# Optimization experiments

Measured on AMD Instinct MI355X. Metric: run time of the kernel, lower is better.

Reference implementation:

```python
import math
import jax, jax.numpy as jnp
from jax import lax

D_MODEL = 2048
BATCH = 4
SEQ = 2048
DEPTH = 4

GDN_HEADS = 8
GDN_HEAD_DIM = 128
GDN_WIDTH = GDN_HEADS * GDN_HEAD_DIM
GDN_CONV = 4
GDN_CHUNK = 64
RWKV_HEAD_DIM = 64
RWKV_HEADS = 16
RWKV_WIDTH = RWKV_HEADS * RWKV_HEAD_DIM
RWKV_DECAY_LORA = 96
RWKV_ICLR_LORA = 96
RWKV_SHIFT_COLS = 3 * RWKV_WIDTH + RWKV_DECAY_LORA + RWKV_ICLR_LORA
RWKV_LN_EPS = 64e-5
S5_GROUP = 16
S5_WIDTH = 1024
S5_GROUPS = S5_WIDTH // S5_GROUP
S5_STATE = 64
N_BRANCH = 3
BRANCH_WIDTH = 1024
NORM_EPS = 1e-6

SPLIT_SIZES = (3 * GDN_WIDTH, GDN_WIDTH, GDN_HEADS, GDN_HEADS,
               RWKV_SHIFT_COLS, RWKV_WIDTH,
               S5_WIDTH, S5_WIDTH,
               N_BRANCH * D_MODEL)
IN_COLS = sum(SPLIT_SIZES)


def _split_cols(t, sizes):
    out, start = [], 0
    for s in sizes:
        out.append(t[..., start:start + s])
        start += s
    return out


def rms_norm(x, w, eps=NORM_EPS):
    xf = x.astype(jnp.float32)
    y = xf * lax.rsqrt(jnp.mean(xf * xf, axis=-1, keepdims=True) + eps)
    return (y * w.astype(jnp.float32)).astype(x.dtype)


def l2_normalize(x, eps=1e-6):
    return x * lax.rsqrt(jnp.sum(x * x, axis=-1, keepdims=True) + eps)


def causal_depthwise_conv(x, w):
    k_width, ch = w.shape
    return lax.conv_general_dilated(x, w[:, None, :].astype(x.dtype), window_strides=(1,),
                                    padding=[(k_width - 1, 0)],
                                    dimension_numbers=('NWC', 'WIO', 'NWC'),
                                    feature_group_count=ch)


def _to_chunks(t, n):
    bsz, _, h = t.shape[:3]
    t = t.reshape((bsz, n, GDN_CHUNK, h) + t.shape[3:])
    return t.transpose((1, 0, 3, 2) + tuple(range(4, t.ndim)))


def gated_delta_rule_chunked(q, k, v, beta, g):
    bsz, seq, h, dk = q.shape
    dv = v.shape[-1]
    n = seq // GDN_CHUNK
    q, k, v, beta, g = (_to_chunks(t, n) for t in (q, k, v, beta, g))
    g_cum = jnp.cumsum(g, axis=-1)
    idx = jnp.arange(GDN_CHUNK)
    strict = idx[:, None] > idx[None, :]
    incl = idx[:, None] >= idx[None, :]
    diff = g_cum[..., :, None] - g_cum[..., None, :]
    decay_strict = jnp.exp(jnp.where(strict, diff, -jnp.inf))
    decay_incl = jnp.exp(jnp.where(incl, diff, -jnp.inf))
    k_beta = k * beta[..., None]
    lower = jnp.einsum('nbhcd,nbhsd->nbhcs', k_beta, k) * decay_strict
    eye = jnp.eye(GDN_CHUNK, dtype=q.dtype)
    t_mat = lax.linalg.triangular_solve(eye + lower, jnp.broadcast_to(eye, lower.shape),
                                        left_side=True, lower=True)
    u = jnp.einsum('nbhcs,nbhse->nbhce', t_mat, v * beta[..., None])
    w = jnp.einsum('nbhcs,nbhsd->nbhcd', t_mat, k_beta * jnp.exp(g_cum)[..., None])
    attn = jnp.einsum('nbhcd,nbhsd->nbhcs', q, k) * decay_incl
    q_dec = q * jnp.exp(g_cum)[..., None]
    g_last = g_cum[..., -1]
    k_dec = k * jnp.exp(g_last[..., None] - g_cum)[..., None]

    def step(state, xs):
        q_i, k_i, u_i, w_i, a_i, gl_i = xs
        v_new = u_i - jnp.einsum('bhcd,bhde->bhce', w_i, state)
        o_i = (jnp.einsum('bhcd,bhde->bhce', q_i, state)
               + jnp.einsum('bhcs,bhse->bhce', a_i, v_new))
        state = state * jnp.exp(gl_i)[..., None, None] + jnp.einsum('bhcd,bhce->bhde', k_i, v_new)
        return state, o_i

    s0 = jnp.zeros((bsz, h, dk, dv), jnp.float32)
    _, o = lax.scan(step, s0, (q_dec, k_dec, u, w, attn, g_last))
    return o.transpose(1, 0, 3, 2, 4).reshape(bsz, seq, h, dv)


def gdn_branch(qkv, z, b_logit, a_logit, conv_w, a_log, dt_bias, norm_w):
    bsz, seq, _ = qkv.shape
    qkv = jax.nn.silu(causal_depthwise_conv(qkv, conv_w)).astype(jnp.float32)
    q, k, v = jnp.split(qkv, 3, axis=-1)
    hs = (bsz, seq, GDN_HEADS, GDN_HEAD_DIM)
    q = l2_normalize(q.reshape(hs)) * (GDN_HEAD_DIM ** -0.5)
    k = l2_normalize(k.reshape(hs))
    v = v.reshape(hs)
    beta = jax.nn.sigmoid(b_logit.astype(jnp.float32))
    g = -jnp.exp(a_log.astype(jnp.float32)) * jax.nn.softplus(
        a_logit.astype(jnp.float32) + dt_bias.astype(jnp.float32))
    o = gated_delta_rule_chunked(q, k, v, beta, g)
    o = rms_norm(o, norm_w) * jax.nn.silu(z.astype(jnp.float32).reshape(hs))
    return o.reshape(bsz, seq, GDN_WIDTH)


def rwkv7_scan(r, w, k, v, kk, a):
    bsz, seq, h, n = r.shape

    def step(state, xs):
        r_t, w_t, k_t, v_t, kk_t, a_t = xs
        sa = jnp.einsum('bhvk,bhk->bhv', state, -kk_t)
        state = (state * w_t[:, :, None, :] + sa[..., None] * (kk_t * a_t)[:, :, None, :]
                 + v_t[..., None] * k_t[:, :, None, :])
        return state, jnp.einsum('bhvk,bhk->bhv', state, r_t)

    xs = tuple(t.transpose(1, 0, 2, 3) for t in (r, w, k, v, kk, a))
    s0 = jnp.zeros((bsz, h, n, n), jnp.float32)
    _, y = lax.scan(step, s0, xs)
    return y.transpose(1, 0, 2, 3)


def rwkv7_branch(feat, z, mu, w0, w_up, a0, a_up, k_k, k_a, r_k, lnx_w, lnx_b):
    bsz, seq, _ = feat.shape
    f32 = jnp.float32
    feat = feat.astype(f32)
    prev = jnp.pad(feat[:, :-1], ((0, 0), (1, 0), (0, 0)))
    feat = feat + (prev - feat) * mu.astype(f32)
    r, k, v, wl, al = _split_cols(feat, (RWKV_WIDTH,) * 3 + (RWKV_DECAY_LORA, RWKV_ICLR_LORA))
    w_pre = w0.astype(f32) + jnp.tanh(wl) @ w_up.astype(f32)
    decay = jnp.exp(-jnp.exp(-jax.nn.softplus(-w_pre) - 0.5))
    a = jax.nn.sigmoid(a0.astype(f32) + al @ a_up.astype(f32))
    hs = (bsz, seq, RWKV_HEADS, RWKV_HEAD_DIM)
    kk = l2_normalize((k * k_k.astype(f32)).reshape(hs))
    k = k * (1.0 + (a - 1.0) * k_a.astype(f32))
    r, k, v, a, decay = (t.reshape(hs) for t in (r, k, v, a, decay))
    y = rwkv7_scan(r, decay, k, v, kk, a)
    mean = jnp.mean(y, axis=-1, keepdims=True)
    var = jnp.mean(jnp.square(y - mean), axis=-1, keepdims=True)
    y = ((y - mean) * lax.rsqrt(var + RWKV_LN_EPS) * lnx_w.astype(f32).reshape(RWKV_HEADS, RWKV_HEAD_DIM)
         + lnx_b.astype(f32).reshape(RWKV_HEADS, RWKV_HEAD_DIM))
    y = y + jnp.sum(r * k * r_k.astype(f32), axis=-1, keepdims=True) * v
    y = y * jax.nn.silu(z.astype(f32).reshape(hs))
    return y.reshape(bsz, seq, RWKV_WIDTH)


def s5_branch(u, z, a_re, a_im, log_dt, b_re, b_im, c_re, c_im, d_skip, glu_w, glu_b):
    bsz, seq, _ = u.shape
    f32 = jnp.float32
    u = u.astype(f32)
    ug = u.reshape(bsz, seq, S5_GROUPS, S5_GROUP)
    a_re, a_im, b_re, b_im, c_re, c_im = (t.astype(f32) for t in (a_re, a_im, b_re, b_im, c_re, c_im))
    dt = jnp.exp(log_dt.astype(f32))[:, None]
    mag = jnp.exp(a_re * dt)
    ab_re, ab_im = mag * jnp.cos(a_im * dt), mag * jnp.sin(a_im * dt)
    den = a_re * a_re + a_im * a_im
    coef_re = ((ab_re - 1.0) * a_re + ab_im * a_im) / den
    coef_im = (ab_im * a_re - (ab_re - 1.0) * a_im) / den
    bb_re = coef_re[..., None] * b_re - coef_im[..., None] * b_im
    bb_im = coef_re[..., None] * b_im + coef_im[..., None] * b_re
    bu_re = jnp.einsum('gpc,blgc->blgp', bb_re, ug)
    bu_im = jnp.einsum('gpc,blgc->blgp', bb_im, ug)
    shp = (1, seq, S5_GROUPS, S5_STATE)
    a_re_t = jnp.broadcast_to(ab_re, shp)
    a_im_t = jnp.broadcast_to(ab_im, shp)

    def combine(e1, e2):
        a1r, a1i, b1r, b1i = e1
        a2r, a2i, b2r, b2i = e2
        return (a1r * a2r - a1i * a2i, a1r * a2i + a1i * a2r,
                a2r * b1r - a2i * b1i + b2r, a2r * b1i + a2i * b1r + b2i)

    _, _, s_re, s_im = lax.associative_scan(combine, (a_re_t, a_im_t, bu_re, bu_im), axis=1)
    y = jnp.einsum('gcp,blgp->blgc', c_re, s_re) - jnp.einsum('gcp,blgp->blgc', c_im, s_im)
    y = y.reshape(bsz, seq, S5_WIDTH) + d_skip.astype(f32) * u
    y = jax.nn.gelu(y)
    y = y * jax.nn.sigmoid(y @ glu_w.astype(f32) + glu_b.astype(f32))
    return y * jax.nn.silu(z.astype(f32))


def setup_inputs(seed: int = 0) -> dict:
    key = jax.random.key(seed)
    ks = iter(jax.random.split(key, 40))
    f32 = jnp.float32

    def nrm(shape, s):
        return s * jax.random.normal(next(ks), shape, f32)

    def unif(shape, lo, hi):
        return jax.random.uniform(next(ks), shape, f32, lo, hi)

    gdn_dt = jnp.exp(unif((DEPTH, GDN_HEADS), math.log(1e-3), math.log(1e-1)))
    return {
        "x": nrm((BATCH, SEQ, D_MODEL), 1.0),
        "norm_w": 1.0 + nrm((DEPTH, D_MODEL), 0.02),
        "w_in": nrm((DEPTH, D_MODEL, IN_COLS), D_MODEL ** -0.5),
        "gdn_conv_w": nrm((DEPTH, GDN_CONV, 3 * GDN_WIDTH), GDN_CONV ** -0.5),
        "gdn_a_log": jnp.log(unif((DEPTH, GDN_HEADS), 1.0, 16.0)),
        "gdn_dt_bias": jnp.log(jnp.expm1(gdn_dt)),
        "gdn_norm_w": 1.0 + nrm((DEPTH, GDN_HEAD_DIM), 0.02),
        "rwkv_mu": unif((DEPTH, RWKV_SHIFT_COLS), 0.0, 1.0),
        "rwkv_w0": unif((DEPTH, RWKV_WIDTH), -6.5, -1.5),
        "rwkv_w_up": nrm((DEPTH, RWKV_DECAY_LORA, RWKV_WIDTH), 0.5 * RWKV_DECAY_LORA ** -0.5),
        "rwkv_a0": nrm((DEPTH, RWKV_WIDTH), 0.1),
        "rwkv_a_up": nrm((DEPTH, RWKV_ICLR_LORA, RWKV_WIDTH), 0.5 * RWKV_ICLR_LORA ** -0.5),
        "rwkv_k_k": 0.85 + nrm((DEPTH, RWKV_WIDTH), 0.05),
        "rwkv_k_a": 1.0 + nrm((DEPTH, RWKV_WIDTH), 0.05),
        "rwkv_r_k": nrm((DEPTH, RWKV_HEADS, RWKV_HEAD_DIM), 0.1),
        "rwkv_lnx_w": 1.0 + nrm((DEPTH, RWKV_WIDTH), 0.02),
        "rwkv_lnx_b": nrm((DEPTH, RWKV_WIDTH), 0.02),
        "s5_a_re": -0.5 + nrm((DEPTH, S5_GROUPS, S5_STATE), 0.01),
        "s5_a_im": jnp.pi * jnp.arange(S5_STATE, dtype=f32)[None, None, :] + nrm((DEPTH, S5_GROUPS, S5_STATE), 0.01),
        "s5_log_dt": unif((DEPTH, S5_GROUPS), math.log(1e-3), math.log(1e-1)),
        "s5_b_re": nrm((DEPTH, S5_GROUPS, S5_STATE, S5_GROUP), (2 * S5_GROUP) ** -0.5),
        "s5_b_im": nrm((DEPTH, S5_GROUPS, S5_STATE, S5_GROUP), (2 * S5_GROUP) ** -0.5),
        "s5_c_re": nrm((DEPTH, S5_GROUPS, S5_GROUP, S5_STATE), (2 * S5_STATE) ** -0.5),
        "s5_c_im": nrm((DEPTH, S5_GROUPS, S5_GROUP, S5_STATE), (2 * S5_STATE) ** -0.5),
        "s5_d": nrm((DEPTH, S5_WIDTH), 1.0),
        "s5_glu_w": nrm((DEPTH, S5_WIDTH, S5_WIDTH), S5_WIDTH ** -0.5),
        "s5_glu_b": nrm((DEPTH, S5_WIDTH), 0.02),
# ... rest of the reference not shown
```

## Files before the change

kernel.hip:

```cpp
#include <hip/hip_runtime.h>
#include <hip/hip_cooperative_groups.h>
#include <cstdio>
#include <cstdint>
namespace cg = cooperative_groups;
namespace pg8 {
#define PG8_LAS __attribute__((address_space(3)))
typedef unsigned short bf16_t;
typedef short bf16x8 __attribute__((ext_vector_type(8)));
typedef float f32x4 __attribute__((ext_vector_type(4)));
typedef unsigned u32x4 __attribute__((ext_vector_type(4)));
constexpr int BM = 256, BK = 64, HALF = 128, HTB = HALF * BK * 2  , STAGE_BYTES = 8 * HTB, NXCD = 8, WGM = 8;

__host__ __device__ __forceinline__ int lds_byte(int r, int c) { const int st = (r >> 4) * 2 + (c >> 5), rr = r & 15, cc = c & 31, ob = rr * 64 + cc * 2; return st * 1024 + (ob ^ (((ob >> 9) & 1) << 5)); }
__host__ __device__ __forceinline__ void stage_rc(int b, int& R, int& C) { const int st = b / 1024, sb = b % 1024, swz = sb ^ (((sb >> 9) & 1) << 5); R = (st >> 1) * 16 + swz / 64; C = (st & 1) * 32 + (swz % 64) / 2; }
__host__ __device__ __forceinline__ int perm32(int rho) { const int n = rho >> 4, i = rho & 15; return 8 * (i >> 2) + 4 * n + (i & 3); }

struct Unit { int pm, pn; };
struct Gemm { const bf16_t* A; const bf16_t* Bt; int M, N, K; };

struct StaticOrder {
    int nM, nN, nwg, G, c;
    __host__ __device__ void init(int M, int N, int G_, int c_) { nM = M / BM; nN = N / BM; nwg = nM * nN; G = G_; c = c_; }
    __host__ __device__ bool next(int i, Unit& u) const {
        const long L = (long)i * G + c; if (L >= nwg) return false;
// ... 207 lines not shown
__device__ __forceinline__ void unpack8(const u32x4 w, float (&f)[8]) { f[0] = bflo(w.x); f[1] = bfhi(w.x); f[2] = bflo(w.y); f[3] = bfhi(w.y); f[4] = bflo(w.z); f[5] = bfhi(w.z); f[6] = bflo(w.w); f[7] = bfhi(w.w); }
__device__ __forceinline__ u32x4 pack8(const float (&f)[8]) { u32x4 w; w.x = pk2(f[0], f[1]); w.y = pk2(f[2], f[3]); w.z = pk2(f[4], f[5]); w.w = pk2(f[6], f[7]); return w; }

namespace pg8 {
struct EpiGlu {
    static constexpr bool PERM = true, AFTER_DRAIN = false;
    const bf16* Y1; const bf16* PROJ; const float* bias; bf16* O;
    __device__ __forceinline__ void operator()(const f32x4 (&acc)[2][2][4][2], const Unit& u, int wr, int wc, int fr, int fq) const {
        int row0 = u.pm * BM + wr * 64 + fr, col0 = u.pn * BM + wc * 32 + 8 * fq;
        asm volatile("" : "+v"(row0), "+v"(col0));
#pragma unroll
        for (int bj = 0; bj < 2; ++bj) {
            const int col = col0 + bj * HALF;
            const f32x4 b0 = *(const f32x4*)(bias + col), b1 = *(const f32x4*)(bias + col + 4);
#pragma unroll
            for (int ai = 0; ai < 2; ++ai)
#pragma unroll
                for (int m = 0; m < 4; ++m) {
                    const size_t row = (size_t)(row0 + ai * HALF + m * 16);
                    const u32x4 y8 = *(const u32x4*)(Y1 + row * 1024 + col), z8 = *(const u32x4*)(PROJ + row * NINP + C_SZ + col);
                    float y[8], z[8], o[8]; unpack8(y8, y); unpack8(z8, z);
                    const f32x4 v0 = acc[ai][bj][m][0] + b0, v1 = acc[ai][bj][m][1] + b1;
                    const float a[8] = {v0[0], v0[1], v0[2], v0[3], v1[0], v1[1], v1[2], v1[3]};
#pragma unroll
                    for (int e = 0; e < 8; ++e) o[e] = y[e] * sigmoidf_(a[e]) * siluf_(z[e]);
                    *(u32x4*)(O + row * 1024 + col) = pack8(o);
                    asm volatile("" ::: "memory");
                }
        }
    }
};
struct EpiBranch {
    static constexpr bool PERM = true, AFTER_DRAIN = false;
    const bf16* PROJ; const float* gate_b; float* ACCF; bf16* MRG;
    __device__ __forceinline__ void operator()(const f32x4 (&acc)[2][2][4][2], const Unit& u, int wr, int wc, int fr, int fq) const {
        const int br = u.pm >> 5, pm = u.pm & 31, pn = u.pn & 7;
        int row0 = pm * BM + wr * 64 + fr, col0 = pn * BM + wc * 32 + 8 * fq;
        asm volatile("" : "+v"(row0), "+v"(col0));
#pragma unroll
        for (int bj = 0; bj < 2; ++bj) {
            const int col = col0 + bj * HALF;
            const f32x4 g0 = *(const f32x4*)(gate_b + br * DM + col), g1 = *(const f32x4*)(gate_b + br * DM + col + 4);
            const float gb[8] = {g0[0], g0[1], g0[2], g0[3], g1[0], g1[1], g1[2], g1[3]};
#pragma unroll
            for (int ai = 0; ai < 2; ++ai)
#pragma unroll
                for (int m = 0; m < 4; ++m) {
                    const size_t row = (size_t)(row0 + ai * HALF + m * 16);
                    const u32x4 l8 = *(const u32x4*)(PROJ + row * NINP + C_GATE + br * DM + col);
                    float gl[8], o[8]; unpack8(l8, gl);
                    const f32x4 v0 = acc[ai][bj][m][0], v1 = acc[ai][bj][m][1];
                    const float a[8] = {v0[0], v0[1], v0[2], v0[3], v1[0], v1[1], v1[2], v1[3]};
#pragma unroll
                    for (int e = 0; e < 8; ++e) o[e] = sigmoidf_(gl[e] + gb[e]) * a[e];
                    float* ap = ACCF + row * DM + col;
                    if (br > 0) { const f32x4 p0 = *(const f32x4*)ap, p1 = *(const f32x4*)(ap + 4);
                        o[0] += p0[0]; o[1] += p0[1]; o[2] += p0[2]; o[3] += p0[3]; o[4] += p1[0]; o[5] += p1[1]; o[6] += p1[2]; o[7] += p1[3]; }
                    if (br < 2) { *(f32x4*)ap = (f32x4){o[0], o[1], o[2], o[3]}; *(f32x4*)(ap + 4) = (f32x4){o[4], o[5], o[6], o[7]}; }
                    else *(u32x4*)(MRG + row * DM + col) = pack8(o);
                    asm volatile("" ::: "memory");
                }
        }
    }
};
struct EpiResid {
    static constexpr bool PERM = true, AFTER_DRAIN = false;
    const float* base; float* out; bf16* xn; const float* nw; unsigned long long* ss;
    __device__ __forceinline__ void operator()(const f32x4 (&acc)[2][2][4][2], const Unit& u, int wr, int wc, int fr, int fq) const {
        int row0 = u.pm * BM + wr * 64 + fr, col0 = u.pn * BM + wc * 32 + 8 * fq;
        asm volatile("" : "+v"(row0), "+v"(col0));
#pragma unroll
        for (int ai = 0; ai < 2; ++ai)
#pragma unroll
            for (int m = 0; m < 4; ++m) {
                const int row = row0 + ai * HALF + m * 16; float sq = 0.f;
#pragma unroll
                for (int bj = 0; bj < 2; ++bj) {
                    const size_t off = (size_t)row * DM + col0 + bj * HALF;
                    const f32x4 o0 = *(const f32x4*)(base + off) + acc[ai][bj][m][0], o1 = *(const f32x4*)(base + off + 4) + acc[ai][bj][m][1];
                    *(f32x4*)(out + off) = o0; *(f32x4*)(out + off + 4) = o1;
                    if (xn) { const f32x4 w0 = *(const f32x4*)(nw + col0 + bj * HALF), w1 = *(const f32x4*)(nw + col0 + bj * HALF + 4);
                        sq += (o0.x * o0.x + o0.y * o0.y) + (o0.z * o0.z + o0.w * o0.w) + (o1.x * o1.x + o1.y * o1.y) + (o1.z * o1.z + o1.w * o1.w);
                        u32x4 p; p.x = pk2(o0.x * w0.x, o0.y * w0.y); p.y = pk2(o0.z * w0.z, o0.w * w0.w); p.z = pk2(o1.x * w1.x, o1.y * w1.y); p.w = pk2(o1.z * w1.z, o1.w * w1.w);
                        *(u32x4*)(xn + off) = p; }
                }
                if (xn) { sq += __shfl_xor(sq, 16); sq += __shfl_xor(sq, 32); if (fq == 0) atomicAdd(ss + row, (unsigned long long)(sq * 65536.f + 0.5f)); }
                asm volatile("" ::: "memory");
            }
    }
};
struct EpiBf16Rs {
    static constexpr bool PERM = true, AFTER_DRAIN = false;
// ... 142 lines not shown
    float* GQ = (float*)(F.ws + WS_GQ); float* GK = (float*)(F.ws + WS_GK); float* GV = (float*)(F.ws + WS_GV); float* GEG = (float*)(F.ws + WS_GEG); float* GBE = (float*)(F.ws + WS_GBE);
    const float* cw = a.in[3] + (size_t)l * 4 * 3072;
    for (int it = F.gw; it < 2048; it += F.NGW) {
        const int h = it & 7, ch = (it >> 3) & 63, b = it >> 9;
        const int t0 = ch * 32; const int c = 2 * F.lane;
        float w[3][4][2], hist[3][3][2];
#pragma unroll
        for (int p = 0; p < 3; ++p)
#pragma unroll
            for (int j = 0; j < 4; ++j) { const f32x2 ww = *(const f32x2*)(cw + j * 3072 + p * 1024 + h * 128 + c); w[p][j][0] = ww.x; w[p][j][1] = ww.y; }
#pragma unroll
        for (int p = 0; p < 3; ++p)
#pragma unroll
            for (int j = 0; j < 3; ++j) { const int t = t0 - 3 + j; unsigned x = 0u;
                if (t >= 0) x = *(const unsigned*)(PROJ + (size_t)(b * SEQ + t) * NINP + C_GQKV + p * 1024 + h * 128 + c);
                hist[p][j][0] = bflo(x); hist[p][j][1] = bfhi(x); }
        const float alog = a.in[4][l * 8 + h], dtb = a.in[5][l * 8 + h]; const float aexp = expf(alog);
        for (int tt = 0; tt < 32; ++tt) {
            const size_t tok = (size_t)(b * SEQ + t0 + tt);
            float o[3][2];
#pragma unroll
            for (int p = 0; p < 3; ++p) {
                const unsigned x = *(const unsigned*)(PROJ + tok * NINP + C_GQKV + p * 1024 + h * 128 + c);
                const float x0 = bflo(x), x1 = bfhi(x);
                const float y0 = w[p][0][0] * hist[p][0][0] + w[p][1][0] * hist[p][1][0] + w[p][2][0] * hist[p][2][0] + w[p][3][0] * x0;
                const float y1 = w[p][0][1] * hist[p][0][1] + w[p][1][1] * hist[p][1][1] + w[p][2][1] * hist[p][2][1] + w[p][3][1] * x1;
                hist[p][0][0] = hist[p][1][0]; hist[p][1][0] = hist[p][2][0]; hist[p][2][0] = x0;
                hist[p][0][1] = hist[p][1][1]; hist[p][1][1] = hist[p][2][1]; hist[p][2][1] = x1;
                o[p][0] = siluf_(y0); o[p][1] = siluf_(y1);
            }
            const float sq = wave_sum(o[0][0] * o[0][0] + o[0][1] * o[0][1]), sk = wave_sum(o[1][0] * o[1][0] + o[1][1] * o[1][1]);
            const float rq = 0.08838834764831845f / sqrtf(sq + 1e-6f), rk = 1.f / sqrtf(sk + 1e-6f);
            const size_t off = tok * 1024 + h * 128 + c;
            *(f32x2*)(GQ + off) = (f32x2){o[0][0] * rq, o[0][1] * rq};
            *(f32x2*)(GK + off) = (f32x2){o[1][0] * rk, o[1][1] * rk};
            *(f32x2*)(GV + off) = (f32x2){o[2][0], o[2][1]};
            if (F.lane == 0) {
                const float bl = bf1(PROJ[tok * NINP + C_GB + h]), al = bf1(PROJ[tok * NINP + C_GA + h]);
                GBE[tok * 8 + h] = sigmoidf_(bl);
                GEG[tok * 8 + h] = expf(-aexp * softplusf_(al + dtb));
            }
        }
    }
}

__device__ __forceinline__ float mix2(unsigned c, unsigned p, float mu0, float mu1, float& o1) {
    const float c0 = bflo(c), c1 = bfhi(c), p0 = bflo(p), p1 = bfhi(p);
    o1 = c1 + (p1 - c1) * mu1; return c0 + (p0 - c0) * mu0;
}
__device__ __forceinline__ void prep_rwkv(const Ctx& F, const Args& a, int l) {
    const bf16* PROJ = (const bf16*)(F.ws + WS_PROJ);
    float* RR = (float*)(F.ws + WS_RR); float* RW = (float*)(F.ws + WS_RW); float* RK = (float*)(F.ws + WS_RK); float* RV = (float*)(F.ws + WS_RV);
    float* RKK = (float*)(F.ws + WS_RKK); float* RKA = (float*)(F.ws + WS_RKA); float* RBON = (float*)(F.ws + WS_RBON);
    const float* mu = a.in[7] + (size_t)l * 3264; const float* w0 = a.in[8] + l * 1024; const float* wup = a.in[9] + (size_t)l * 96 * 1024;
    const float* a0 = a.in[10] + l * 1024; const float* aup = a.in[11] + (size_t)l * 96 * 1024; const float* kk_ = a.in[12] + l * 1024; const float* ka_ = a.in[13] + l * 1024; const float* rk_ = a.in[14] + l * 1024;
    LAS float* A1 = (LAS float*)F.lds; LAS float* A2 = A1 + 16 * 96;
    const int j = F.tid, c = 2 * j;
    const f32x2 mur = *(const f32x2*)(mu + c), muk = *(const f32x2*)(mu + 1024 + c), muv = *(const f32x2*)(mu + 2048 + c);
    const f32x2 w0v = *(const f32x2*)(w0 + c), a0v = *(const f32x2*)(a0 + c), kkv = *(const f32x2*)(kk_ + c), kav = *(const f32x2*)(ka_ + c), rkv = *(const f32x2*)(rk_ + c);
    for (int tile = F.vcu; tile < TOK / 16; tile += F.G) {
        __syncthreads();
        for (int e = F.tid; e < 16 * 192; e += NTHREADS) {
            const int tl = e / 192, i = e - tl * 192; const size_t tok = (size_t)tile * 16 + tl;
            const float cur = bf1(PROJ[tok * NINP + C_RF + 3072 + i]);
            const float prv = (tok & (SEQ - 1)) ? bf1(PROJ[(tok - 1) * NINP + C_RF + 3072 + i]) : 0.f;
            const float m = cur + (prv - cur) * mu[3072 + i];
            if (i < 96) A1[tl * 96 + i] = tanhf(m); else A2[tl * 96 + i - 96] = m;
        }
        __syncthreads();
// ... 1 lines not shown
#pragma unroll
        for (int tl = 0; tl < 16; ++tl) { accw[tl][0] = 0.f; accw[tl][1] = 0.f; acca[tl][0] = 0.f; acca[tl][1] = 0.f; }
        for (int i = 0; i < 96; i += 4) {
            f32x2 wu[4], au[4];
#pragma unroll
            for (int q = 0; q < 4; ++q) { wu[q] = *(const f32x2*)(wup + (size_t)(i + q) * 1024 + c); au[q] = *(const f32x2*)(aup + (size_t)(i + q) * 1024 + c); }
#pragma unroll
            for (int tl = 0; tl < 16; ++tl) {
                const f32x4 x1 = *(const LAS f32x4*)(A1 + tl * 96 + i), x2 = *(const LAS f32x4*)(A2 + tl * 96 + i);
#pragma unroll
                for (int q = 0; q < 4; ++q) { accw[tl][0] += x1[q] * wu[q].x; accw[tl][1] += x1[q] * wu[q].y; acca[tl][0] += x2[q] * au[q].x; acca[tl][1] += x2[q] * au[q].y; }
            }
        }
#pragma unroll
        for (int tl = 0; tl < 16; ++tl) {
            const size_t tok = (size_t)tile * 16 + tl; const bool hp = (tok & (SEQ - 1)) != 0;
            const bf16* cp = PROJ + tok * NINP + C_RF + c; const bf16* pp = cp - NINP;
            const unsigned cr = *(const unsigned*)cp, ck = *(const unsigned*)(cp + 1024), cv = *(const unsigned*)(cp + 2048);
            const unsigned pr = hp ? *(const unsigned*)pp : 0u, pk = hp ? *(const unsigned*)(pp + 1024) : 0u, pv = hp ? *(const unsigned*)(pp + 2048) : 0u;
            float r1, k1, v1; const float r0 = mix2(cr, pr, mur.x, mur.y, r1), k0 = mix2(ck, pk, muk.x, muk.y, k1), v0 = mix2(cv, pv, muv.x, muv.y, v1);
            const float wp0 = w0v.x + accw[tl][0], wp1 = w0v.y + accw[tl][1];
            const float d0 = expf(-expf(-softplusf_(-wp0) - 0.5f)), d1 = expf(-expf(-softplusf_(-wp1) - 0.5f));
            const float aa0 = sigmoidf_(a0v.x + acca[tl][0]), aa1 = sigmoidf_(a0v.y + acca[tl][1]);
            const float q0 = k0 * kkv.x, q1 = k1 * kkv.y;
            float ss = q0 * q0 + q1 * q1;
#pragma unroll
            for (int o = 1; o < 32; o <<= 1) ss += __shfl_xor(ss, o);
            const float rn = 1.f / sqrtf(ss + 1e-6f); const float n0 = q0 * rn, n1 = q1 * rn;
            const float km0 = k0 * (1.f + (aa0 - 1.f) * kav.x), km1 = k1 * (1.f + (aa1 - 1.f) * kav.y);
            float bo = r0 * km0 * rkv.x + r1 * km1 * rkv.y;
#pragma unroll
            for (int o = 1; o < 32; o <<= 1) bo += __shfl_xor(bo, o);
            const size_t off = tok * 1024 + c;
            *(f32x2*)(RR + off) = (f32x2){r0, r1}; *(f32x2*)(RW + off) = (f32x2){d0, d1}; *(f32x2*)(RK + off) = (f32x2){km0, km1}; *(f32x2*)(RV + off) = (f32x2){v0, v1};
            *(f32x2*)(RKK + off) = (f32x2){-n0, -n1}; *(f32x2*)(RKA + off) = (f32x2){n0 * aa0, n1 * aa1};
            if ((F.lane & 31) == 0) RBON[tok * 16 + (c >> 6)] = bo;
        }
    }
}

#ifndef SCM
#define SCM 7
#endif
#ifndef REPM
#define REPM 0
#endif
constexpr int CH = 32;
#define WFENCE() do { __builtin_amdgcn_fence(__ATOMIC_RELEASE, "wavefront"); __builtin_amdgcn_wave_barrier(); __builtin_amdgcn_fence(__ATOMIC_ACQUIRE, "wavefront"); } while (0)

struct GStep { f32x4 k0, k1, q0, q1; float v, eg, be; };
constexpr int G_BUF = 2 * CH * 128 + CH * 32 + 2 * CH;
__device__ __forceinline__ void gdn_lds(GStep& s, const LAS float* buf, int st, int rg, int colL) {
    s.k0 = *(const LAS f32x4*)(buf + st * 128 + rg * 4); s.k1 = *(const LAS f32x4*)(buf + st * 128 + 64 + rg * 4);
    s.q0 = *(const LAS f32x4*)(buf + CH * 128 + st * 128 + rg * 4); s.q1 = *(const LAS f32x4*)(buf + CH * 128 + st * 128 + 64 + rg * 4);
    s.v = buf[2 * CH * 128 + st * 32 + colL]; s.eg = buf[2 * CH * 128 + CH * 32 + st]; s.be = buf[2 * CH * 128 + CH * 32 + CH + st];
}
__device__ __forceinline__ void gdn_step(const GStep& s, f32x2 (&S)[4], LAS float* ob, bool wr) {
    const f32x2 k01 = s.k0.xy, k23 = s.k0.zw, k45 = s.k1.xy, k67 = s.k1.zw;
    const f32x2 a2 = (k01 * S[0] + k23 * S[1]) + (k45 * S[2] + k67 * S[3]);
    const float ks = allred16(a2.x + a2.y);
    const float cc = s.be * (s.v - s.eg * ks);
    S[0] = S[0] * s.eg + k01 * cc; S[1] = S[1] * s.eg + k23 * cc; S[2] = S[2] * s.eg + k45 * cc; S[3] = S[3] * s.eg + k67 * cc;
    const f32x2 o2 = (s.q0.xy * S[0] + s.q0.zw * S[1]) + (s.q1.xy * S[2] + s.q1.zw * S[3]);
    const float o = allred16(o2.x + o2.y);
    if (wr) *ob = o;
}
struct GStage { f32x4 k[2], q[2], v; float e; };
__device__ __forceinline__ void gdn_gload(GStage& g, const float* GK, const float* GQ, const float* GV, const float* GEG, const float* GBE, int t0, int tid) {
#pragma unroll
    for (int r = 0; r < 2; ++r) { const int i = tid + 512 * r, st = i >> 5, f4 = i & 31; g.k[r] = *(const f32x4*)(GK + (size_t)(t0 + st) * 1024 + 4 * f4); g.q[r] = *(const f32x4*)(GQ + (size_t)(t0 + st) * 1024 + 4 * f4); }
    if (tid < 256) g.v = *(const f32x4*)(GV + (size_t)(t0 + (tid >> 3)) * 1024 + 4 * (tid & 7));
    else if (tid < 288) g.e = GEG[(size_t)(t0 + tid - 256) * 8];
    else if (tid < 320) g.e = GBE[(size_t)(t0 + tid - 288) * 8];
}
__device__ __forceinline__ void gdn_gstore(const GStage& g, LAS float* buf, int tid) {
#pragma unroll
    for (int r = 0; r < 2; ++r) { const int i = tid + 512 * r; *(LAS f32x4*)(buf + 4 * i) = g.k[r]; *(LAS f32x4*)(buf + CH * 128 + 4 * i) = g.q[r]; }
    if (tid < 256) *(LAS f32x4*)(buf + 2 * CH * 128 + 4 * tid) = g.v;
    else if (tid < 320) buf[2 * CH * 128 + CH * 32 + (tid - 256)] = g.e;
}
__device__ __forceinline__ void gdn_block(const Ctx& F, int vb) {
    const int bh = vb >> 2, qt = vb & 3, b = bh >> 3, h = bh & 7, colL = F.wave * 4 + (F.lane >> 4), rg = F.lane & 15;
    const size_t base = (size_t)b * SEQ;
    const float* GK = (const float*)(F.ws + WS_GK) + base * 1024 + h * 128; const float* GQ = (const float*)(F.ws + WS_GQ) + base * 1024 + h * 128;
    const float* GV = (const float*)(F.ws + WS_GV) + base * 1024 + h * 128 + qt * 32;
    const float* GEG = (const float*)(F.ws + WS_GEG) + base * 8 + h; const float* GBE = (const float*)(F.ws + WS_GBE) + base * 8 + h;
    float* GO = (float*)(F.ws + WS_GO) + base * 1024 + h * 128 + qt * 32;
    LAS float* lb = (LAS float*)F.lds; LAS float* obase = lb + 2 * G_BUF;
    f32x2 S[4] = {{0.f, 0.f}, {0.f, 0.f}, {0.f, 0.f}, {0.f, 0.f}};
    const bool wr = rg == 0;
    GStage g;
    gdn_gload(g, GK, GQ, GV, GEG, GBE, 0, F.tid); gdn_gstore(g, lb, F.tid);
    __syncthreads();
    for (int c = 0; c < SEQ / CH; ++c) {
        const LAS float* buf = lb + (c & 1) * G_BUF; LAS float* ob = obase + (c & 1) * (CH * 32) + colL;
        if (c + 1 < SEQ / CH) gdn_gload(g, GK, GQ, GV, GEG, GBE, (c + 1) * CH, F.tid);
        GStep R0, R1, R2, R3;
        gdn_lds(R0, buf, 0, rg, colL); gdn_lds(R1, buf, 1, rg, colL);
#pragma unroll 1
        for (int s = 0; s < CH; s += 4) {
            gdn_lds(R2, buf, s + 2, rg, colL); gdn_step(R0, S, ob + s * 32, wr);
            gdn_lds(R3, buf, s + 3, rg, colL); gdn_step(R1, S, ob + (s + 1) * 32, wr);
            gdn_lds(R0, buf, (s + 4) & (CH - 1), rg, colL); gdn_step(R2, S, ob + (s + 2) * 32, wr);
            gdn_lds(R1, buf, (s + 5) & (CH - 1), rg, colL); gdn_step(R3, S, ob + (s + 3) * 32, wr);
        }
        if (c + 1 < SEQ / CH) gdn_gstore(g, lb + ((c + 1) & 1) * G_BUF, F.tid);
        __syncthreads();
        if (F.tid < 256) *(f32x4*)(GO + (size_t)(c * CH + (F.tid >> 3)) * 1024 + 4 * (F.tid & 7)) = *(const LAS f32x4*)(obase + (c & 1) * (CH * 32) + 4 * F.tid);
    }
}

struct RStep { f32x4 w, n, a, k, r; float v; };
constexpr int R_BUF = CH * (5 * 64 + 32);
__device__ __forceinline__ void rwkv_lds(RStep& s, const LAS float* buf, int st, int cq, int rowL) {
    s.w = *(const LAS f32x4*)(buf + st * 64 + 4 * cq); s.n = *(const LAS f32x4*)(buf + CH * 64 + st * 64 + 4 * cq); s.a = *(const LAS f32x4*)(buf + 2 * CH * 64 + st * 64 + 4 * cq);
    s.k = *(const LAS f32x4*)(buf + 3 * CH * 64 + st * 64 + 4 * cq); s.r = *(const LAS f32x4*)(buf + 4 * CH * 64 + st * 64 + 4 * cq); s.v = buf[5 * CH * 64 + st * 32 + rowL];
}
__device__ __forceinline__ void rwkv_step(const RStep& s, f32x4& S, LAS float* ob, bool wr) {
    float sa = (S.x * s.n.x + S.y * s.n.y) + (S.z * s.n.z + S.w * s.n.w);
    sa = allred16(sa);
    S = S * s.w + sa * s.a + s.v * s.k;
    float y = (S.x * s.r.x + S.y * s.r.y) + (S.z * s.r.z + S.w * s.r.w);
    y = allred16(y);
    if (wr) *ob = y;
}
struct RStage { f32x4 x[5], v; };
__device__ __forceinline__ void rwkv_gload(RStage& g, const float* const (&src)[5], const float* RV, int t0, int tid) {
    const int st = tid >> 4, f4 = tid & 15;
#pragma unroll
    for (int q = 0; q < 5; ++q) g.x[q] = *(const f32x4*)(src[q] + (size_t)(t0 + st) * 1024 + 4 * f4);
    if (tid < 256) g.v = *(const f32x4*)(RV + (size_t)(t0 + (tid >> 3)) * 1024 + 4 * (tid & 7));
}
__device__ __forceinline__ void rwkv_gstore(const RStage& g, LAS float* buf, int tid) {
#pragma unroll
    for (int q = 0; q < 5; ++q) *(LAS f32x4*)(buf + q * CH * 64 + 4 * tid) = g.x[q];
    if (tid < 256) *(LAS f32x4*)(buf + 5 * CH * 64 + 4 * tid) = g.v;
}
__device__ __forceinline__ void rwkv_block(const Ctx& F, int vb) {
    const int bh = vb >> 1, hf = vb & 1, b = bh >> 4, h = bh & 15, rowL = F.wave * 4 + (F.lane >> 4), cq = F.lane & 15;
    const size_t base = (size_t)b * SEQ * 1024 + h * 64;
    const float* const src[5] = {(const float*)(F.ws + WS_RW) + base, (const float*)(F.ws + WS_RKK) + base, (const float*)(F.ws + WS_RKA) + base, (const float*)(F.ws + WS_RK) + base, (const float*)(F.ws + WS_RR) + base};
    const float* RV = (const float*)(F.ws + WS_RV) + base + hf * 32;
    float* RY = (float*)(F.ws + WS_RY) + base + hf * 32;
    LAS float* lb = (LAS float*)F.lds; LAS float* obase = lb + 2 * R_BUF;
    f32x4 S = {0.f, 0.f, 0.f, 0.f};
    const bool wr = cq == 0;
    RStage g;
    rwkv_gload(g, src, RV, 0, F.tid); rwkv_gstore(g, lb, F.tid);
    __syncthreads();
    for (int c = 0; c < SEQ / CH; ++c) {
        const LAS float* buf = lb + (c & 1) * R_BUF; LAS float* ob = obase + (c & 1) * (CH * 32) + rowL;
        if (c + 1 < SEQ / CH) rwkv_gload(g, src, RV, (c + 1) * CH, F.tid);
        RStep R0, R1, R2, R3;
        rwkv_lds(R0, buf, 0, cq, rowL); rwkv_lds(R1, buf, 1, cq, rowL);
#pragma unroll 1
        for (int s = 0; s < CH; s += 4) {
            rwkv_lds(R2, buf, s + 2, cq, rowL); rwkv_step(R0, S, ob + s * 32, wr);
            rwkv_lds(R3, buf, s + 3, cq, rowL); rwkv_step(R1, S, ob + (s + 1) * 32, wr);
            rwkv_lds(R0, buf, (s + 4) & (CH - 1), cq, rowL); rwkv_step(R2, S, ob + (s + 2) * 32, wr);
            rwkv_lds(R1, buf, (s + 5) & (CH - 1), cq, rowL); rwkv_step(R3, S, ob + (s + 3) * 32, wr);
        }
        if (c + 1 < SEQ / CH) rwkv_gstore(g, lb + ((c + 1) & 1) * R_BUF, F.tid);
        __syncthreads();
        if (F.tid < 256) *(f32x4*)(RY + (size_t)(c * CH + (F.tid >> 3)) * 1024 + 4 * (F.tid & 7)) = *(const LAS f32x4*)(obase + (c & 1) * (CH * 32) + 4 * F.tid);
    }
}

typedef short bf16x8_t __attribute__((ext_vector_type(8)));
constexpr int S5_SROW = 136;
constexpr int S5_WAVE_B = 16 * S5_SROW * 2 + 1024;
__device__ __forceinline__ void s5_block(const Ctx& F, const Args& a, int l, int it) {
    const int b = it >> 6, g = it & 63, p = F.lane, tl = F.lane >> 4, c = F.lane & 15, w = F.wave;
    const bf16* PROJ = (const bf16*)(F.ws + WS_PROJ); bf16* SY = (bf16*)(F.ws + WS_SY);
    LAS float* se = (LAS float*)F.lds;
    LAS unsigned char* wb = F.lds + 4096 + w * S5_WAVE_B;
    LAS bf16* sbuf = (LAS bf16*)wb; LAS float* uall = (LAS float*)(wb + 16 * S5_SROW * 2);
    const size_t gp = ((size_t)l * 64 + g) * 64 + p;
    const float dt = expf(a.in[19][l * 64 + g]); const float are = a.in[17][gp], aim = a.in[18][gp];
    const float mag = expf(are * dt), abr = mag * cosf(aim * dt), abi = mag * sinf(aim * dt);
    const float den = are * are + aim * aim, cr = ((abr - 1.f) * are + abi * aim) / den, ci = (abi * are - (abr - 1.f) * aim) / den;
    float Bre[16], Bim[16];
#pragma unroll
    for (int q = 0; q < 4; ++q) { const f32x4 br = *(const f32x4*)(a.in[20] + gp * 16 + 4 * q), bi = *(const f32x4*)(a.in[21] + gp * 16 + 4 * q);
#pragma unroll
        for (int e = 0; e < 4; ++e) { Bre[4 * q + e] = cr * br[e] - ci * bi[e]; Bim[4 * q + e] = cr * bi[e] + ci * br[e]; } }
// ... 76 lines not shown
    for (int r5 = 0; r5 < 1 + ((REPM >> 9) & 1); ++r5) for (int vb = F.vcu; vb < 256; vb += F.G) s5_block(F, a, l, vb);
    for (int rg_ = 0; rg_ < 1 + ((REPM >> 10) & 1); ++rg_) for (int vb = F.vcu; vb < 256; vb += F.G) {
        if (vb < 128) { gdn_block(F, vb); if (REPM & 2048) gdn_block(F, vb); }
        else { rwkv_block(F, vb - 128); if (REPM & 4096) rwkv_block(F, vb - 128); }
    }
}

__device__ __forceinline__ void post_phase(const Ctx& F, const Args& a, int l, int gw, int ngw) {
    const bf16* PROJ = (const bf16*)(F.ws + WS_PROJ); bf16* OBR = (bf16*)(F.ws + WS_OBR);
    const float* GO = (const float*)(F.ws + WS_GO); const float* RY = (const float*)(F.ws + WS_RY); const float* RV = (const float*)(F.ws + WS_RV); const float* RBON = (const float*)(F.ws + WS_RBON);
    const int c0 = 16 * F.lane;
    float nw[16], lw[16], lb[16];
#pragma unroll
    for (int e = 0; e < 16; ++e) { nw[e] = a.in[6][l * 128 + (c0 & 127) + e]; lw[e] = a.in[15][l * 1024 + c0 + e]; lb[e] = a.in[16][l * 1024 + c0 + e]; }
    for (int tok = gw; tok < TOK; tok += ngw) {
        { float o[16];
#pragma unroll
          for (int q = 0; q < 4; ++q) { const f32x4 v = *(const f32x4*)(GO + (size_t)tok * 1024 + c0 + 4 * q); o[4 * q] = v.x; o[4 * q + 1] = v.y; o[4 * q + 2] = v.z; o[4 * q + 3] = v.w; }
          float ss = 0.f;
#pragma unroll
          for (int e = 0; e < 16; ++e) ss += o[e] * o[e];
          ss = allred8(ss);
          const float rs = 1.f / sqrtf(ss * (1.f / 128.f) + 1e-6f);
          float z[16]; { float z0[8], z1[8]; unpack8(*(const u32x4*)(PROJ + (size_t)tok * NINP + C_GZ + c0), z0); unpack8(*(const u32x4*)(PROJ + (size_t)tok * NINP + C_GZ + c0 + 8), z1);
#pragma unroll
              for (int e = 0; e < 8; ++e) { z[e] = z0[e]; z[8 + e] = z1[e]; } }
          float r0[8], r1[8];
#pragma unroll
          for (int e = 0; e < 8; ++e) { r0[e] = o[e] * rs * nw[e] * siluf_(z[e]); r1[e] = o[8 + e] * rs * nw[8 + e] * siluf_(z[8 + e]); }
          *(u32x4*)(OBR + (size_t)tok * 1024 + c0) = pack8(r0); *(u32x4*)(OBR + (size_t)tok * 1024 + c0 + 8) = pack8(r1); }
        { float y[16], v[16];
#pragma unroll
          for (int q = 0; q < 4; ++q) { const f32x4 t = *(const f32x4*)(RY + (size_t)tok * 1024 + c0 + 4 * q); y[4 * q] = t.x; y[4 * q + 1] = t.y; y[4 * q + 2] = t.z; y[4 * q + 3] = t.w;
              const f32x4 w = *(const f32x4*)(RV + (size_t)tok * 1024 + c0 + 4 * q); v[4 * q] = w.x; v[4 * q + 1] = w.y; v[4 * q + 2] = w.z; v[4 * q + 3] = w.w; }
          float s = 0.f;
#pragma unroll
          for (int e = 0; e < 16; ++e) s += y[e];
          s += dppf<0xB1>(s); s += dppf<0x4E>(s);
          const float mean = s * (1.f / 64.f); float q2 = 0.f;
#pragma unroll
          for (int e = 0; e < 16; ++e) { const float d = y[e] - mean; q2 += d * d; }
          q2 += dppf<0xB1>(q2); q2 += dppf<0x4E>(q2);
          const float rs = 1.f / sqrtf(q2 * (1.f / 64.f) + 64e-5f);
          const float bon = RBON[(size_t)tok * 16 + (c0 >> 6)];
          float z[16]; { float z0[8], z1[8]; unpack8(*(const u32x4*)(PROJ + (size_t)tok * NINP + C_RZ + c0), z0); unpack8(*(const u32x4*)(PROJ + (size_t)tok * NINP + C_RZ + c0 + 8), z1);
#pragma unroll
              for (int e = 0; e < 8; ++e) { z[e] = z0[e]; z[8 + e] = z1[e]; } }
          float r0[8], r1[8];
#pragma unroll
          for (int e = 0; e < 8; ++e) { r0[e] = ((y[e] - mean) * rs * lw[e] + lb[e] + bon * v[e]) * siluf_(z[e]); r1[e] = ((y[8 + e] - mean) * rs * lw[8 + e] + lb[8 + e] + bon * v[8 + e]) * siluf_(z[8 + e]); }
          bf16* ob = OBR + (size_t)TOK * 1024 + (size_t)tok * 1024 + c0;
          *(u32x4*)ob = pack8(r0); *(u32x4*)(ob + 8) = pack8(r1); }
    }
}

#ifndef PHM
#define PHM 0xFFFF
#endif
#ifndef REPM
#define REPM 0
#endif
__global__ void __launch_bounds__(NTHREADS, 2) hybrid_fwd(Args a) {
    extern __shared__ __attribute__((aligned(16))) unsigned char lds_raw[];
    Ctx F;
    F.lds = (LAS unsigned char*)lds_raw; F.ws = a.ws;
    F.G = gridDim.x; { const int bx = blockIdx.x; F.vcu = (F.G % 8 == 0) ? (bx % 8) * (F.G / 8) + bx / 8 : bx; }
    F.NGW = F.G * NWAVES;
    cg::grid_group grid = cg::this_grid();
    if (threadIdx.x < 8) ((volatile LAS unsigned*)(F.lds + MISC_OFF))[threadIdx.x] = 0u;
    __syncthreads();
    grid.sync();
    XcdBarrier bar = xcd_barrier_post((unsigned*)(a.ws + WS_CTL), (volatile LAS unsigned*)(F.lds + MISC_OFF));
    bf16* XN = (bf16*)(a.ws + WS_XN); bf16* PROJ = (bf16*)(a.ws + WS_PROJ);
    int rep = 0;
    for (int ph = a.ph_lo; ph < a.ph_hi; ) {
        { int t_ = threadIdx.x; asm volatile("" : "+v"(t_)); F.tid = t_; F.lane = t_ & 63; F.wave = __builtin_amdgcn_readfirstlane(t_ >> 6); F.gw = F.vcu * NWAVES + F.wave; }
        if (ph == NPHASES - 1) { for (int m = F.gw; m < TOK; m += F.NGW) rms_row(a.out + (size_t)m * DM, a.in[30], nullptr, nullptr, a.out + (size_t)m * DM, F.lane); }
        else if (ph == 0) { if (PHM & 1) phase0(F, a);
            if (REPM & 128) { if (!rep) { rep = 1; __syncthreads(); continue; } rep = 0; } }
        else {
            const int l = (ph - 1) / PH_PER_LAYER, k = (ph - 1) % PH_PER_LAYER;
            if (k == 0 && (PHM & 2)) {
                pg8::Gemm g{XN, (const bf16*)(a.ws + WS_WIN) + (size_t)l * NINP * DM, TOK, NINP, DM}; pg8::StaticOrder S; S.init(TOK, NINP, F.G, (int)blockIdx.x);
                pg8::EpiBf16Rs E{PROJ, NINP, (const unsigned long long*)(a.ws + WS_CTL + CTL_SS) + (size_t)l * TOK};
                pg8::gemm_phase<pg8::EpiBf16Rs, pg8::StaticOrder, true, true>(F.lds, g, S, E);
            } else if (k == 1) { prep_gdn(F, a, l); if (REPM & 8192) prep_gdn(F, a, l); prep_rwkv(F, a, l); if (REPM & 16384) prep_rwkv(F, a, l); }
            else if (k == 2) { if (PHM & 16) scan_phase(F, a, l); }
            else if (k == 3 && (PHM & 32)) {
                const bool split = F.G >= 192;
                if (!split) { post_phase(F, a, l, F.gw, F.NGW); __syncthreads(); }
                if (!split || (int)blockIdx.x < 128) {
                    pg8::Gemm g{(const bf16*)(a.ws + WS_SY), (const bf16*)(a.ws + WS_WGLU) + (size_t)l * 1024 * 1024, TOK, 1024, 1024}; pg8::StaticOrder S; S.init(TOK, 1024, F.G, (int)blockIdx.x);
                    pg8::EpiGlu E{(const bf16*)(a.ws + WS_SY), PROJ, a.in[26] + l * 1024, (bf16*)(a.ws + WS_OBR) + (size_t)2 * TOK * 1024};
                    pg8::gemm_phase<pg8::EpiGlu, pg8::StaticOrder, true, true>(F.lds, g, S, E);
                } else post_phase(F, a, l, ((int)blockIdx.x - 128) * NWAVES + F.wave, (F.G - 128) * NWAVES);
            } else if (k == 4 && (PHM & 64)) {
                pg8::Gemm g{(const bf16*)(a.ws + WS_OBR), (const bf16*)(a.ws + WS_WBR) + (size_t)l * 3 * DM * 1024, 3 * TOK, 3 * DM, 1024};
                pg8::BranchOrder S; S.base.init(TOK, DM, F.G, (int)blockIdx.x);
                pg8::EpiBranch E{PROJ, a.in[27] + (size_t)l * 3 * DM, (float*)(a.ws + WS_ACCF), (bf16*)(a.ws + WS_MRG)};
                pg8::gemm_phase<pg8::EpiBranch, pg8::BranchOrder, true, true>(F.lds, g, S, E);
            } else if (k == 5 && (PHM & 128)) {
                pg8::Gemm g{(const bf16*)(a.ws + WS_MRG), (const bf16*)(a.ws + WS_WOUT) + (size_t)l * DM * DM, TOK, DM, DM}; pg8::StaticOrder S; S.init(TOK, DM, F.G, (int)blockIdx.x);
                pg8::EpiResid E{l == 0 ? a.in[0] : a.out, a.out, l + 1 < DEPTH ? XN : nullptr, a.in[1] + (size_t)(l + 1 < DEPTH ? l + 1 : 0) * DM, (unsigned long long*)(a.ws + WS_CTL + CTL_SS) + (size_t)(l + 1 < DEPTH ? l + 1 : 0) * TOK};
                pg8::gemm_phase<pg8::EpiResid, pg8::StaticOrder, true, true>(F.lds, g, S, E);
            }
            if (REPM && !rep && ((REPM >> k) & 1)) { rep = 1; __syncthreads(); continue; }
            rep = 0;
        }
        if (ph + 1 < a.ph_hi) {
            xcd_barrier(bar);
            if (REPM & 256) xcd_barrier(bar);
        }
        ++ph;
    }
}

#ifndef MK_MULTI
#define MK_MULTI 0
#endif
extern "C" void kernel_launch(void* const* d_in, const int* in_sizes, int n_in, void* d_out, int out_size, void* d_ws, size_t ws_size, hipStream_t stream) {
    static int grid = 0;
    if (grid == 0) {
        if (n_in != 31 || out_size != TOK * DM || ws_size < WS_END) { fprintf(stderr, "kernel_launch: unexpected shapes (n_in %d out %d ws %zu)\n", n_in, out_size, ws_size); grid = -1; return; }
        int dev = 0, cus = 0, per_cu = 0;
        hipGetDevice(&dev); hipDeviceGetAttribute(&cus, hipDeviceAttributeMultiprocessorCount, dev);
        if (hipFuncSetAttribute((const void*)hybrid_fwd, hipFuncAttributeMaxDynamicSharedMemorySize, LDS_BYTES) != hipSuccess) { fprintf(stderr, "kernel_launch: hipFuncSetAttribute failed\n"); grid = -1; return; }
        if (hipOccupancyMaxActiveBlocksPerMultiprocessor(&per_cu, (const void*)hybrid_fwd, NTHREADS, LDS_BYTES) != hipSuccess || per_cu < 1) per_cu = 1;
        (void)hipGetLastError();
        grid = cus * per_cu;
        fprintf(stderr, "kernel_launch: grid %d (cus %d x %d)\n", grid, cus, per_cu);
    }
    if (grid < 0) return;
// ... 14 lines not shown
```

Baseline: 6.830 ms.

## Store scan inputs and branch accumulator in bf16 instead of fp32

Switches several intermediate workspace tensors from fp32 to bf16: the GDN q/k/v tensors, most RWKV scan inputs (r, k, v, kk*a), and the cross-branch partial accumulator in the branch-projection epilogue. The scan loaders now fetch packed bf16 and widen to fp32 when writing into LDS, and the RWKV post-phase reads v as bf16. This roughly halves global memory traffic for these intermediates, in exchange for lost precision in the scan inputs and in the summed branch outputs.

```diff
diff --git a/kernel.hip b/kernel.hip
--- a/kernel.hip
+++ b/kernel.hip
@@ -263,11 +263,12 @@
 };
 struct EpiBranch {
     static constexpr bool PERM = true, AFTER_DRAIN = false;
-    const bf16* PROJ; const float* gate_b; float* ACCF; bf16* MRG;
+    const bf16* PROJ; const float* gate_b; bf16* ACC; bf16* MRG;
     __device__ __forceinline__ void operator()(const f32x4 (&acc)[2][2][4][2], const Unit& u, int wr, int wc, int fr, int fq) const {
         const int br = u.pm >> 5, pm = u.pm & 31, pn = u.pn & 7;
         int row0 = pm * BM + wr * 64 + fr, col0 = pn * BM + wc * 32 + 8 * fq;
         asm volatile("" : "+v"(row0), "+v"(col0));
+        bf16* dst = br < 2 ? ACC : MRG;
 #pragma unroll
         for (int bj = 0; bj < 2; ++bj) {
             const int col = col0 + bj * HALF;
@@ -284,11 +285,10 @@
                     const float a[8] = {v0[0], v0[1], v0[2], v0[3], v1[0], v1[1], v1[2], v1[3]};
 #pragma unroll
                     for (int e = 0; e < 8; ++e) o[e] = sigmoidf_(gl[e] + gb[e]) * a[e];
-                    float* ap = ACCF + row * DM + col;
-                    if (br > 0) { const f32x4 p0 = *(const f32x4*)ap, p1 = *(const f32x4*)(ap + 4);
-                        o[0] += p0[0]; o[1] += p0[1]; o[2] += p0[2]; o[3] += p0[3]; o[4] += p1[0]; o[5] += p1[1]; o[6] += p1[2]; o[7] += p1[3]; }
-                    if (br < 2) { *(f32x4*)ap = (f32x4){o[0], o[1], o[2], o[3]}; *(f32x4*)(ap + 4) = (f32x4){o[4], o[5], o[6], o[7]}; }
-                    else *(u32x4*)(MRG + row * DM + col) = pack8(o);
+                    if (br > 0) { float p[8]; unpack8(*(const u32x4*)(ACC + row * DM + col), p);
+#pragma unroll
+                        for (int e = 0; e < 8; ++e) o[e] += p[e]; }
+                    *(u32x4*)(dst + row * DM + col) = pack8(o);
                     asm volatile("" ::: "memory");
                 }
         }
@@ -497,9 +497,9 @@
             const float sq = wave_sum(o[0][0] * o[0][0] + o[0][1] * o[0][1]), sk = wave_sum(o[1][0] * o[1][0] + o[1][1] * o[1][1]);
             const float rq = 0.08838834764831845f / sqrtf(sq + 1e-6f), rk = 1.f / sqrtf(sk + 1e-6f);
             const size_t off = tok * 1024 + h * 128 + c;
-            *(f32x2*)(GQ + off) = (f32x2){o[0][0] * rq, o[0][1] * rq};
-            *(f32x2*)(GK + off) = (f32x2){o[1][0] * rk, o[1][1] * rk};
-            *(f32x2*)(GV + off) = (f32x2){o[2][0], o[2][1]};
+            *(unsigned*)((bf16*)GQ + off) = pk2(o[0][0] * rq, o[0][1] * rq);
+            *(unsigned*)((bf16*)GK + off) = pk2(o[1][0] * rk, o[1][1] * rk);
+            *(unsigned*)((bf16*)GV + off) = pk2(o[2][0], o[2][1]);
             if (F.lane == 0) {
                 const float bl = bf1(PROJ[tok * NINP + C_GB + h]), al = bf1(PROJ[tok * NINP + C_GA + h]);
                 GBE[tok * 8 + h] = sigmoidf_(bl);
@@ -567,8 +567,8 @@
 #pragma unroll
             for (int o = 1; o < 32; o <<= 1) bo += __shfl_xor(bo, o);
             const size_t off = tok * 1024 + c;
-            *(f32x2*)(RR + off) = (f32x2){r0, r1}; *(f32x2*)(RW + off) = (f32x2){d0, d1}; *(f32x2*)(RK + off) = (f32x2){km0, km1}; *(f32x2*)(RV + off) = (f32x2){v0, v1};
-            *(f32x2*)(RKK + off) = (f32x2){-n0, -n1}; *(f32x2*)(RKA + off) = (f32x2){n0 * aa0, n1 * aa1};
+            *(unsigned*)((bf16*)RR + off) = pk2(r0, r1); *(f32x2*)(RW + off) = (f32x2){d0, d1}; *(unsigned*)((bf16*)RK + off) = pk2(km0, km1); *(unsigned*)((bf16*)RV + off) = pk2(v0, v1);
+            *(f32x2*)(RKK + off) = (f32x2){-n0, -n1}; *(unsigned*)((bf16*)RKA + off) = pk2(n0 * aa0, n1 * aa1);
             if ((F.lane & 31) == 0) RBON[tok * 16 + (c >> 6)] = bo;
         }
     }
@@ -600,25 +600,23 @@
     const float o = allred16(o2.x + o2.y);
     if (wr) *ob = o;
 }
-struct GStage { f32x4 k[2], q[2], v; float e; };
-__device__ __forceinline__ void gdn_gload(GStage& g, const float* GK, const float* GQ, const float* GV, const float* GEG, const float* GBE, int t0, int tid) {
-#pragma unroll
-    for (int r = 0; r < 2; ++r) { const int i = tid + 512 * r, st = i >> 5, f4 = i & 31; g.k[r] = *(const f32x4*)(GK + (size_t)(t0 + st) * 1024 + 4 * f4); g.q[r] = *(const f32x4*)(GQ + (size_t)(t0 + st) * 1024 + 4 * f4); }
-    if (tid < 256) g.v = *(const f32x4*)(GV + (size_t)(t0 + (tid >> 3)) * 1024 + 4 * (tid & 7));
-    else if (tid < 288) g.e = GEG[(size_t)(t0 + tid - 256) * 8];
-    else if (tid < 320) g.e = GBE[(size_t)(t0 + tid - 288) * 8];
-}
+struct GStage { u32x4 k, q, v; float e; };
+__device__ __forceinline__ void gdn_gload(GStage& g, const bf16* GK, const bf16* GQ, const bf16* GV, const float* GEG, const float* GBE, int t0, int tid) {
+    { const int st = tid >> 4, f8 = tid & 15; g.k = *(const u32x4*)(GK + (size_t)(t0 + st) * 1024 + 8 * f8); g.q = *(const u32x4*)(GQ + (size_t)(t0 + st) * 1024 + 8 * f8); }
+    { const int i = tid & 127; g.v = *(const u32x4*)(GV + (size_t)(t0 + (i >> 2)) * 1024 + 8 * (i & 3)); }
+    { const int i = tid & 63; const float* p = (i < 32 ? GEG : GBE); g.e = p[(size_t)(t0 + (i & 31)) * 8]; }
+}
+__device__ __forceinline__ void st8(LAS float* d, const u32x4 w) { float f[8]; unpack8(w, f); *(LAS f32x4*)d = (f32x4){f[0], f[1], f[2], f[3]}; *(LAS f32x4*)(d + 4) = (f32x4){f[4], f[5], f[6], f[7]}; }
 __device__ __forceinline__ void gdn_gstore(const GStage& g, LAS float* buf, int tid) {
-#pragma unroll
-    for (int r = 0; r < 2; ++r) { const int i = tid + 512 * r; *(LAS f32x4*)(buf + 4 * i) = g.k[r]; *(LAS f32x4*)(buf + CH * 128 + 4 * i) = g.q[r]; }
-    if (tid < 256) *(LAS f32x4*)(buf + 2 * CH * 128 + 4 * tid) = g.v;
-    else if (tid < 320) buf[2 * CH * 128 + CH * 32 + (tid - 256)] = g.e;
+    st8(buf + 8 * tid, g.k); st8(buf + CH * 128 + 8 * tid, g.q);
+    if (tid < 128) st8(buf + 2 * CH * 128 + 8 * tid, g.v);
+    else if (tid >= 256 && tid < 320) buf[2 * CH * 128 + CH * 32 + (tid - 256)] = g.e;
 }
 __device__ __forceinline__ void gdn_block(const Ctx& F, int vb) {
     const int bh = vb >> 2, qt = vb & 3, b = bh >> 3, h = bh & 7, colL = F.wave * 4 + (F.lane >> 4), rg = F.lane & 15;
     const size_t base = (size_t)b * SEQ;
-    const float* GK = (const float*)(F.ws + WS_GK) + base * 1024 + h * 128; const float* GQ = (const float*)(F.ws + WS_GQ) + base * 1024 + h * 128;
-    const float* GV = (const float*)(F.ws + WS_GV) + base * 1024 + h * 128 + qt * 32;
+    const bf16* GK = (const bf16*)(F.ws + WS_GK) + base * 1024 + h * 128; const bf16* GQ = (const bf16*)(F.ws + WS_GQ) + base * 1024 + h * 128;
+    const bf16* GV = (const bf16*)(F.ws + WS_GV) + base * 1024 + h * 128 + qt * 32;
     const float* GEG = (const float*)(F.ws + WS_GEG) + base * 8 + h; const float* GBE = (const float*)(F.ws + WS_GBE) + base * 8 + h;
     float* GO = (float*)(F.ws + WS_GO) + base * 1024 + h * 128 + qt * 32;
     LAS float* lb = (LAS float*)F.lds; LAS float* obase = lb + 2 * G_BUF;
@@ -659,33 +657,33 @@
     y = allred16(y);
     if (wr) *ob = y;
 }
-struct RStage { f32x4 x[5], v; };
-__device__ __forceinline__ void rwkv_gload(RStage& g, const float* const (&src)[5], const float* RV, int t0, int tid) {
-    const int st = tid >> 4, f4 = tid & 15;
-#pragma unroll
-    for (int q = 0; q < 5; ++q) g.x[q] = *(const f32x4*)(src[q] + (size_t)(t0 + st) * 1024 + 4 * f4);
-    if (tid < 256) g.v = *(const f32x4*)(RV + (size_t)(t0 + (tid >> 3)) * 1024 + 4 * (tid & 7));
+struct RStage { f32x4 x[2]; u32x4 y[3], v; };
+__device__ __forceinline__ void rwkv_gload(RStage& g, const float* RW, const float* RN, const bf16* RA, const bf16* RKp, const bf16* RRp, const bf16* RV, int t0, int tid) {
+    { const int st = tid >> 4, f4 = tid & 15; g.x[0] = *(const f32x4*)(RW + (size_t)(t0 + st) * 1024 + 4 * f4); g.x[1] = *(const f32x4*)(RN + (size_t)(t0 + st) * 1024 + 4 * f4); }
+    { const int i = tid & 255; const size_t o = (size_t)(t0 + (i >> 3)) * 1024 + 8 * (i & 7); g.y[0] = *(const u32x4*)(RA + o); g.y[1] = *(const u32x4*)(RKp + o); g.y[2] = *(const u32x4*)(RRp + o); }
+    { const int i = tid & 127; g.v = *(const u32x4*)(RV + (size_t)(t0 + (i >> 2)) * 1024 + 8 * (i & 3)); }
 }
 __device__ __forceinline__ void rwkv_gstore(const RStage& g, LAS float* buf, int tid) {
-#pragma unroll
-    for (int q = 0; q < 5; ++q) *(LAS f32x4*)(buf + q * CH * 64 + 4 * tid) = g.x[q];
-    if (tid < 256) *(LAS f32x4*)(buf + 5 * CH * 64 + 4 * tid) = g.v;
+    *(LAS f32x4*)(buf + 4 * tid) = g.x[0]; *(LAS f32x4*)(buf + CH * 64 + 4 * tid) = g.x[1];
+    if (tid < 256) { st8(buf + 2 * CH * 64 + 8 * tid, g.y[0]); st8(buf + 3 * CH * 64 + 8 * tid, g.y[1]); st8(buf + 4 * CH * 64 + 8 * tid, g.y[2]); }
+    else if (tid < 384) st8(buf + 5 * CH * 64 + 8 * (tid - 256), g.v);
 }
 __device__ __forceinline__ void rwkv_block(const Ctx& F, int vb) {
     const int bh = vb >> 1, hf = vb & 1, b = bh >> 4, h = bh & 15, rowL = F.wave * 4 + (F.lane >> 4), cq = F.lane & 15;
     const size_t base = (size_t)b * SEQ * 1024 + h * 64;
-    const float* const src[5] = {(const float*)(F.ws + WS_RW) + base, (const float*)(F.ws + WS_RKK) + base, (const float*)(F.ws + WS_RKA) + base, (const float*)(F.ws + WS_RK) + base, (const float*)(F.ws + WS_RR) + base};
-    const float* RV = (const float*)(F.ws + WS_RV) + base + hf * 32;
+    const float* RW = (const float*)(F.ws + WS_RW) + base; const float* RN = (const float*)(F.ws + WS_RKK) + base;
+    const bf16* RA = (const bf16*)(F.ws + WS_RKA) + base; const bf16* RKp = (const bf16*)(F.ws + WS_RK) + base; const bf16* RRp = (const bf16*)(F.ws + WS_RR) + base;
+    const bf16* RV = (const bf16*)(F.ws + WS_RV) + base + hf * 32;
     float* RY = (float*)(F.ws + WS_RY) + base + hf * 32;
     LAS float* lb = (LAS float*)F.lds; LAS float* obase = lb + 2 * R_BUF;
     f32x4 S = {0.f, 0.f, 0.f, 0.f};
     const bool wr = cq == 0;
     RStage g;
-    rwkv_gload(g, src, RV, 0, F.tid); rwkv_gstore(g, lb, F.tid);
+    rwkv_gload(g, RW, RN, RA, RKp, RRp, RV, 0, F.tid); rwkv_gstore(g, lb, F.tid);
     __syncthreads();
     for (int c = 0; c < SEQ / CH; ++c) {
         const LAS float* buf = lb + (c & 1) * R_BUF; LAS float* ob = obase + (c & 1) * (CH * 32) + rowL;
-        if (c + 1 < SEQ / CH) rwkv_gload(g, src, RV, (c + 1) * CH, F.tid);
+        if (c + 1 < SEQ / CH) rwkv_gload(g, RW, RN, RA, RKp, RRp, RV, (c + 1) * CH, F.tid);
         RStep R0, R1, R2, R3;
         rwkv_lds(R0, buf, 0, cq, rowL); rwkv_lds(R1, buf, 1, cq, rowL);
 #pragma unroll 1
@@ -828,7 +826,10 @@
         { float y[16], v[16];
 #pragma unroll
           for (int q = 0; q < 4; ++q) { const f32x4 t = *(const f32x4*)(RY + (size_t)tok * 1024 + c0 + 4 * q); y[4 * q] = t.x; y[4 * q + 1] = t.y; y[4 * q + 2] = t.z; y[4 * q + 3] = t.w;
-              const f32x4 w = *(const f32x4*)(RV + (size_t)tok * 1024 + c0 + 4 * q); v[4 * q] = w.x; v[4 * q + 1] = w.y; v[4 * q + 2] = w.z; v[4 * q + 3] = w.w; }
+          }
+          { float va[8], vb[8]; unpack8(*(const u32x4*)((const bf16*)RV + (size_t)tok * 1024 + c0), va); unpack8(*(const u32x4*)((const bf16*)RV + (size_t)tok * 1024 + c0 + 8), vb);
+#pragma unroll
+              for (int e = 0; e < 8; ++e) { v[e] = va[e]; v[8 + e] = vb[e]; } }
           float s = 0.f;
 #pragma unroll
           for (int e = 0; e < 16; ++e) s += y[e];
@@ -893,7 +894,7 @@
             } else if (k == 4 && (PHM & 64)) {
                 pg8::Gemm g{(const bf16*)(a.ws + WS_OBR), (const bf16*)(a.ws + WS_WBR) + (size_t)l * 3 * DM * 1024, 3 * TOK, 3 * DM, 1024};
                 pg8::BranchOrder S; S.base.init(TOK, DM, F.G, (int)blockIdx.x);
-                pg8::EpiBranch E{PROJ, a.in[27] + (size_t)l * 3 * DM, (float*)(a.ws + WS_ACCF), (bf16*)(a.ws + WS_MRG)};
+                pg8::EpiBranch E{PROJ, a.in[27] + (size_t)l * 3 * DM, (bf16*)(a.ws + WS_ACCF), (bf16*)(a.ws + WS_MRG)};
                 pg8::gemm_phase<pg8::EpiBranch, pg8::BranchOrder, true, true>(F.lds, g, S, E);
             } else if (k == 5 && (PHM & 128)) {
                 pg8::Gemm g{(const bf16*)(a.ws + WS_MRG), (const bf16*)(a.ws + WS_WOUT) + (size_t)l * DM * DM, TOK, DM, DM}; pg8::StaticOrder S; S.init(TOK, DM, F.G, (int)blockIdx.x);
```

New measurement: 6.710 ms. No clear change (-1.7%).
